# Kernel tuning notes

Hardware: AMD Instinct MI355X
Metric: run time of the kernel (lower is better)

## Reference

```python
import math
import jax, jax.numpy as jnp
from jax import lax

D_MODEL = 1024
BATCH = 8
SEQ = 2048
DEPTH = 1
DEC_BATCH = 16
DEC_SEQ = 2048

N_META = 16
SSM_HEADS = 16
SSM_HEAD_DIM = 64
D_SSM = SSM_HEADS * SSM_HEAD_DIM
SSM_GROUPS = 2
HEADS_PER_GROUP = SSM_HEADS // SSM_GROUPS
D_STATE = 128
D_CONV = 5
D_CONV_CH = D_SSM + 2 * SSM_GROUPS * D_STATE
CHUNK = 128
META_PAD = CHUNK - N_META
MLA_HEADS = 8
QK_NOPE_DIM = 64
QK_ROPE_DIM = 32
V_HEAD_DIM = 64
Q_LORA_RANK = 384
KV_LORA_RANK = 256
D_ATTN = MLA_HEADS * V_HEAD_DIM
ROPE_THETA = 10000.0
Q_BLOCK = 128
D_MIX = D_SSM + D_ATTN
SPLIT_Z = D_SSM
SPLIT_XBC = SPLIT_Z + D_CONV_CH
SPLIT_DT = SPLIT_XBC + 2 * SSM_HEADS
SPLIT_CQ = SPLIT_DT + Q_LORA_RANK
SPLIT_CKV = SPLIT_CQ + KV_LORA_RANK
D_IN_PROJ = SPLIT_CKV + QK_ROPE_DIM
PEER_HEADS = 8
N_KEYS = 128
N_EXPERTS = N_KEYS * N_KEYS
PEER_TOPK = 16
D_KEY = 256
D_SUBKEY = D_KEY // 2
PEER_BLOCK = 256
DEEPNORM_ALPHA = (2.0 * DEPTH) ** 0.25
DEEPNORM_BETA = (8.0 * DEPTH) ** -0.25
EPS = 1e-5


def layer_norm(x, g, b):
    xf = x.astype(jnp.float32)
    mu = jnp.mean(xf, -1, keepdims=True)
    var = jnp.mean(jnp.square(xf - mu), -1, keepdims=True)
    return ((xf - mu) * lax.rsqrt(var + EPS) * g.astype(jnp.float32) + b.astype(jnp.float32)).astype(x.dtype)


def rms_norm(x, g):
    xf = x.astype(jnp.float32)
    ms = jnp.mean(jnp.square(xf), -1, keepdims=True)
    return (xf * lax.rsqrt(ms + EPS) * g.astype(jnp.float32)).astype(x.dtype)


def depthwise_conv(x, w, bias):
    c = x.shape[-1]
    y = lax.conv_general_dilated(x, w[:, None, :].astype(x.dtype), window_strides=(1,),
                                 padding=[(D_CONV // 2, D_CONV // 2)],
                                 dimension_numbers=("NWC", "WIO", "NWC"), feature_group_count=c)
    return y + bias.astype(x.dtype)


def segsum(a):
    t = a.shape[-1]
    cs = jnp.cumsum(a, -1)
    d = cs[..., :, None] - cs[..., None, :]
    mask = jnp.tril(jnp.ones((t, t), dtype=bool))
    return jnp.where(mask, d, -jnp.inf)


def ssd_chunked(xdt, da, bm, cm):
    b, lp = xdt.shape[:2]
    nc = lp // CHUNK
    x = xdt.reshape(b, nc, CHUNK, SSM_GROUPS, HEADS_PER_GROUP, SSM_HEAD_DIM)
    bc = bm.reshape(b, nc, CHUNK, SSM_GROUPS, D_STATE)
    cc = cm.reshape(b, nc, CHUNK, SSM_GROUPS, D_STATE)
    a = da.reshape(b, nc, CHUNK, SSM_GROUPS, HEADS_PER_GROUP).transpose(0, 3, 4, 1, 2)
    a_cs = jnp.cumsum(a, -1)
    lmat = jnp.exp(segsum(a))
    cb = jnp.einsum("bclgn,bcsgn->bcgls", cc, bc)
    y_diag = jnp.einsum("bcgls,bghcls,bcsghp->bclghp", cb, lmat, x)
    decay_states = jnp.exp(a_cs[..., -1:] - a_cs)
    states = jnp.einsum("bclgn,bghcl,bclghp->bcghpn", bc, decay_states, x)
    states = jnp.concatenate([jnp.zeros_like(states[:, :1]), states], axis=1)
    a_last = jnp.pad(a_cs[..., -1], ((0, 0), (0, 0), (0, 0), (1, 0)))
    chunk_decay = jnp.exp(segsum(a_last))
    new_states = jnp.einsum("bghzc,bcghpn->bzghpn", chunk_decay, states)
    prev_states = new_states[:, :-1]
    y_off = jnp.einsum("bclgn,bcghpn,bghcl->bclghp", cc, prev_states, jnp.exp(a_cs))
    return (y_diag + y_off).reshape(b, lp, SSM_GROUPS, HEADS_PER_GROUP, SSM_HEAD_DIM)


def rope_tables(pos):
    half = QK_ROPE_DIM // 2
    inv = ROPE_THETA ** (-jnp.arange(half, dtype=jnp.float32) / half)
    ang = pos[:, None] * inv[None, :]
    return jnp.cos(ang), jnp.sin(ang)


def apply_rope(x, cos, sin):
    x1, x2 = jnp.split(x, 2, axis=-1)
    return jnp.concatenate([x1 * cos - x2 * sin, x1 * sin + x2 * cos], -1).astype(x.dtype)


def block_attention(q_nope, q_rope, k_nope, k_rope, v):
    b, l, h, _ = q_nope.shape
    nb = -(-l // Q_BLOCK)
    pad = nb * Q_BLOCK - l

    def to_blocks(t):
        t = jnp.pad(t, ((0, 0), (0, pad), (0, 0), (0, 0)))
        return t.reshape(b, nb, Q_BLOCK, h, t.shape[-1]).transpose(1, 0, 2, 3, 4)

    scale = 1.0 / math.sqrt(QK_NOPE_DIM + QK_ROPE_DIM)

    def one_block(qb):
        qn, qr = qb
        s = jnp.einsum("bqhd,bkhd->bhqk", qn, k_nope) + jnp.einsum("bqhr,bkr->bhqk", qr, k_rope)
        pr = jax.nn.softmax(s.astype(jnp.float32) * scale, axis=-1)
        return jnp.einsum("bhqk,bkhd->bqhd", pr.astype(v.dtype), v)

    o = lax.map(one_block, (to_blocks(q_nope), to_blocks(q_rope)))
    return o.transpose(1, 0, 2, 3, 4).reshape(b, nb * Q_BLOCK, h, V_HEAD_DIM)[:, :l]


def pad_front(t):
    return jnp.pad(t, [(0, 0), (META_PAD, 0)] + [(0, 0)] * (t.ndim - 2))


def hybrid_mixer(h, pos, p):
    b, l, _ = h.shape
    proj = h @ p["w_in"]
    z = proj[..., :SPLIT_Z]
    xbc = proj[..., SPLIT_Z:SPLIT_XBC]
    dt_raw = proj[..., SPLIT_XBC:SPLIT_DT].astype(jnp.float32)
    c_q = proj[..., SPLIT_DT:SPLIT_CQ]
    c_kv = proj[..., SPLIT_CQ:SPLIT_CKV]
    k_rope = proj[..., SPLIT_CKV:]

    xbc = jax.nn.silu(depthwise_conv(xbc, p["conv_w"], p["conv_b"]))
    xs = xbc[..., :D_SSM].reshape(b, l, SSM_GROUPS, HEADS_PER_GROUP, SSM_HEAD_DIM)
    bm = xbc[..., D_SSM:D_SSM + SSM_GROUPS * D_STATE].reshape(b, l, SSM_GROUPS, D_STATE)
    cm = xbc[..., D_SSM + SSM_GROUPS * D_STATE:].reshape(b, l, SSM_GROUPS, D_STATE)
    gh = (SSM_GROUPS, HEADS_PER_GROUP)
    dt_f = jax.nn.softplus(dt_raw[..., :SSM_HEADS] + p["dt_bias_fwd"].astype(jnp.float32)).reshape(b, l, *gh)
    dt_b = jax.nn.softplus(dt_raw[..., SSM_HEADS:] + p["dt_bias_bwd"].astype(jnp.float32)).reshape(b, l, *gh)
    a_f = -jnp.exp(p["a_log_fwd"].astype(jnp.float32)).reshape(gh)
    a_b = -jnp.exp(p["a_log_bwd"].astype(jnp.float32)).reshape(gh)
    xs_p, bm_p, cm_p = pad_front(xs), pad_front(bm), pad_front(cm)
    dt_f_p, dt_b_p = pad_front(dt_f), pad_front(dt_b)
    y_f = ssd_chunked(xs_p * dt_f_p[..., None], dt_f_p * a_f, bm_p, cm_p)
    flip = lambda t: jnp.flip(t, axis=1)
    y_b = flip(ssd_chunked(flip(xs_p * dt_b_p[..., None]), flip(dt_b_p * a_b), flip(bm_p), flip(cm_p)))
    y = (y_f + y_b)[:, META_PAD:] + p["d_skip"].astype(jnp.float32).reshape(*gh, 1) * xs
    y = y.reshape(b, l, D_SSM).astype(h.dtype)
    y_ssm = rms_norm(y * jax.nn.silu(z), p["ssm_norm_g"])

    q = (rms_norm(c_q, p["q_norm_g"]) @ p["w_uq"]).reshape(b, l, MLA_HEADS, QK_NOPE_DIM + QK_ROPE_DIM)
    kv = (rms_norm(c_kv, p["kv_norm_g"]) @ p["w_ukv"]).reshape(b, l, MLA_HEADS, QK_NOPE_DIM + V_HEAD_DIM)
    cos, sin = rope_tables(pos)
    q_nope = q[..., :QK_NOPE_DIM]
    q_rope = apply_rope(q[..., QK_NOPE_DIM:], cos[:, None, :], sin[:, None, :])
    k_nope = kv[..., :QK_NOPE_DIM]
    v = kv[..., QK_NOPE_DIM:]
    k_rope = apply_rope(k_rope, cos, sin)
    o = block_attention(q_nope, q_rope, k_nope, k_rope, v).reshape(b, l, D_ATTN)
    y_attn = rms_norm(o.astype(h.dtype), p["attn_norm_g"])

    return jnp.concatenate([y_ssm, y_attn], axis=-1) @ p["w_out"]


def peer_ffn(h, p):
    b, l, d = h.shape
    t = b * l
    nblk = -(-t // PEER_BLOCK)
    xt = jnp.pad(h.reshape(t, d), ((0, nblk * PEER_BLOCK - t), (0, 0))).reshape(nblk, PEER_BLOCK, d)
    w_q, sub_keys, u_tab, v_tab = p["peer_w_query"], p["peer_sub_keys"], p["peer_u"], p["peer_v"]

    def block(xb):
        q = (xb @ w_q).reshape(PEER_BLOCK, PEER_HEADS, 2, D_SUBKEY)
        s1 = jnp.einsum("thd,hnd->thn", q[:, :, 0], sub_keys[0]).astype(jnp.float32)
        s2 = jnp.einsum("thd,hnd->thn", q[:, :, 1], sub_keys[1]).astype(jnp.float32)
        v1, i1 = lax.top_k(s1, PEER_TOPK)
        v2, i2 = lax.top_k(s2, PEER_TOPK)
        cand = (v1[..., :, None] + v2[..., None, :]).reshape(PEER_BLOCK, PEER_HEADS, PEER_TOPK * PEER_TOPK)
        cidx = (i1[..., :, None] * N_KEYS + i2[..., None, :]).reshape(PEER_BLOCK, PEER_HEADS, PEER_TOPK * PEER_TOPK)
        top_s, sel = lax.top_k(cand, PEER_TOPK)
        experts = jnp.take_along_axis(cidx, sel, axis=-1)
        g = jax.nn.softmax(top_s, axis=-1)
        u = jnp.take(u_tab, experts, axis=0)
        act = jax.nn.gelu(jnp.einsum("thkd,td->thk", u, xb).astype(jnp.float32), approximate=False)
        ve = jnp.take(v_tab, experts, axis=0)
        return jnp.einsum("thk,thkd->td", (g * act).astype(ve.dtype), ve)

    out = lax.map(block, xt).reshape(nblk * PEER_BLOCK, d)[:t]
    return out.reshape(b, l, d).astype(h.dtype)


def encode(x, meta_tokens, ln_in_g, ln_in_b, layer_params):
    b, s, _ = x.shape
    meta = jnp.broadcast_to(meta_tokens.astype(x.dtype)[None], (b, N_META, D_MODEL))
    h = layer_norm(jnp.concatenate([meta, x], axis=1), ln_in_g, ln_in_b)
    pos = jnp.arange(s + N_META, dtype=jnp.float32)
    for li in range(DEPTH):
        p = {k: w[li] for k, w in layer_params.items()}
        h = layer_norm(DEEPNORM_ALPHA * h + hybrid_mixer(h, pos, p), p["ln1_g"], p["ln1_b"])
        h = layer_norm(DEEPNORM_ALPHA * h + peer_ffn(h, p), p["ln2_g"], p["ln2_b"])
    return h[:, N_META:]


def setup_inputs(seed: int = 0) -> dict:
    key = jax.random.key(seed)
    ks = jax.random.split(key, 32)
    nrm = lambda k, shape, s: jax.random.normal(k, shape, jnp.float32) * s
    gain = lambda k, n: 1.0 + 0.02 * jax.random.normal(k, (DEPTH, n), jnp.float32)
    bias = lambda k, n: 0.02 * jax.random.normal(k, (DEPTH, n), jnp.float32)

    def dt_bias(k):
        dt = jnp.exp(jax.random.uniform(k, (DEPTH, SSM_HEADS), jnp.float32, math.log(1e-3), math.log(1e-1)))
        return dt + jnp.log(-jnp.expm1(-dt))

    return {
        "x_prompt": jax.random.normal(ks[0], (BATCH, SEQ, D_MODEL), jnp.float32),
        "x_sample": jax.random.normal(ks[1], (DEC_BATCH, DEC_SEQ, D_MODEL), jnp.float32),
# ... rest of the reference not shown
```

## Files before the change

kernel.hip:

```cpp
#include <hip/hip_runtime.h>
#include <hip/hip_cooperative_groups.h>
#include <cstdio>
#include <cstdint>
namespace cg = cooperative_groups;

typedef unsigned short bf16_t;
typedef short bf16x8 __attribute__((ext_vector_type(8)));
typedef float f32x4 __attribute__((ext_vector_type(4)));
typedef float f32x16 __attribute__((ext_vector_type(16)));
typedef unsigned u32x4 __attribute__((ext_vector_type(4)));
typedef unsigned u32x2 __attribute__((ext_vector_type(2)));

#define NTHREADS 512
#define LAS __attribute__((address_space(3)))
constexpr int DM = 1024;
constexpr int NSEQ = 24, SEQ = 2048, NMETA = 16, LSEQ = 2064;
constexpr int TX = NSEQ * SEQ;
constexpr int TM = TX + NMETA;
constexpr int TP = 49408;
constexpr int LP = 2176, NCH = 17, MPAD = 112;
constexpr int DINP = 3328;
constexpr float EPS = 1e-5f;
constexpr float ALPHA = 1.189207115002721f;
constexpr size_t LDS_BYTES = 160 * 1024;
// ... 82 lines not shown
      int k = i >> 7, d = i & 127;
      wq_s[i] = p.peer_wq[(size_t)(k0 + k) * 2048 + hj2 * 128 + d];
    }
    for (int i = phase_tid(); i < 128 * 128; i += NTHREADS) {
      int n = i >> 7, d = i & 127;
      sk_s[n * 129 + d] = skp[i];
    }
    __syncthreads();
    const int n = phase_tid() & 127, kq = phase_tid() >> 7;
    float acc[8];
#pragma unroll
    for (int i = 0; i < 8; ++i) acc[i] = 0.f;
    for (int d = 0; d < 128; ++d) {
      float s = sk_s[n * 129 + d];
#pragma unroll
      for (int i = 0; i < 8; ++i) acc[i] += wq_s[(kq * 8 + i) * 128 + d] * s;
    }
    u32x4 v;
    v[0] = pk_bf16(acc[0], acc[1]); v[1] = pk_bf16(acc[2], acc[3]);
    v[2] = pk_bf16(acc[4], acc[5]); v[3] = pk_bf16(acc[6], acc[7]);
    *(u32x4*)(p.WpT + (size_t)(hj2 * 128 + n) * 1024 + k0 + kq * 8) = v;
  }
}

__device__ void ln_in_phase(const Params& p) {
  const int lane = phase_tid() & 63, wid = phase_tid() >> 6;
  const int stride = gridDim.x * 8;
  auto src_of = [&](int row) -> const float* {
    return row < 8 * SEQ ? p.x_prompt + (size_t)row * DM : row < TX ? p.x_sample + (size_t)(row - 8 * SEQ) * DM : p.meta + (size_t)(row - TX) * DM;
  };
  int row = blockIdx.x * 8 + wid;
  f32x4 nx[4];
  if (row < TM) { const float* sp = src_of(row);
#pragma unroll
    for (int c = 0; c < 4; ++c) nx[c] = *(const f32x4*)(sp + c * 256 + lane * 4); }
  for (; row < TP; row += stride) {
    bf16_t* dst = p.h0 + (size_t)row * DM;
    if (row >= TM) {
      u32x4 zv = {0u, 0u, 0u, 0u};
      *(u32x4*)(dst + lane * 8) = zv; *(u32x4*)(dst + 512 + lane * 8) = zv;
      continue;
    }
    float v[16];
#pragma unroll
    for (int c = 0; c < 4; ++c)
#pragma unroll
      for (int j = 0; j < 4; ++j) v[c * 4 + j] = nx[c][j];
    if (row + stride < TM) { const float* sp = src_of(row + stride);
#pragma unroll
      for (int c = 0; c < 4; ++c) nx[c] = *(const f32x4*)(sp + c * 256 + lane * 4); }
    float s = 0.f;
#pragma unroll
    for (int j = 0; j < 16; ++j) s += v[j];
    const float mu = wave_sum(s) * (1.f / DM);
    float s2 = 0.f;
#pragma unroll
    for (int j = 0; j < 16; ++j) { float d = v[j] - mu; s2 += d * d; }
    const float rstd = rsqrtf(wave_sum(s2) * (1.f / DM) + EPS);
#pragma unroll
    for (int c = 0; c < 4; ++c) {
      const f32x4 g = *(const f32x4*)(p.ln_in_g + c * 256 + lane * 4), bb = *(const f32x4*)(p.ln_in_b + c * 256 + lane * 4);
      float o[4];
#pragma unroll
      for (int j = 0; j < 4; ++j) o[j] = (v[c * 4 + j] - mu) * rstd * g[j] + bb[j];
      *(u32x2*)(dst + c * 256 + lane * 4) = (u32x2){pk_bf16(o[0], o[1]), pk_bf16(o[2], o[3])};
    }
  }
}

__device__ __forceinline__ u32x4 pack8(const float (&v)[8]) {
  u32x4 w;
  w[0] = pk_bf16(v[0], v[1]); w[1] = pk_bf16(v[2], v[3]); w[2] = pk_bf16(v[4], v[5]); w[3] = pk_bf16(v[6], v[7]);
  return w;
}
__device__ __forceinline__ unsigned fkey(float f) {
  unsigned u = __float_as_uint(f);
  return u ^ (((unsigned)((int)u >> 31)) | 0x80000000u);
}
__device__ __forceinline__ float keyf(unsigned k) {
  unsigned u = (k & 0x80000000u) ? (k ^ 0x80000000u) : ~k;
  return __uint_as_float(u);
}
__device__ __forceinline__ void sort16_desc(unsigned (&v)[16]) {
  { unsigned _h = max(v[0], v[1]); v[1] = min(v[0], v[1]); v[0] = _h; }
  { unsigned _h = max(v[2], v[3]); v[2] = min(v[2], v[3]); v[3] = _h; }
  { unsigned _h = max(v[4], v[5]); v[5] = min(v[4], v[5]); v[4] = _h; }
  { unsigned _h = max(v[6], v[7]); v[6] = min(v[6], v[7]); v[7] = _h; }
  { unsigned _h = max(v[8], v[9]); v[9] = min(v[8], v[9]); v[8] = _h; }
  { unsigned _h = max(v[10], v[11]); v[10] = min(v[10], v[11]); v[11] = _h; }
  { unsigned _h = max(v[12], v[13]); v[13] = min(v[12], v[13]); v[12] = _h; }
  { unsigned _h = max(v[14], v[15]); v[14] = min(v[14], v[15]); v[15] = _h; }
  { unsigned _h = max(v[0], v[2]); v[2] = min(v[0], v[2]); v[0] = _h; }
  { unsigned _h = max(v[1], v[3]); v[3] = min(v[1], v[3]); v[1] = _h; }
  { unsigned _h = max(v[4], v[6]); v[4] = min(v[4], v[6]); v[6] = _h; }
  { unsigned _h = max(v[5], v[7]); v[5] = min(v[5], v[7]); v[7] = _h; }
  { unsigned _h = max(v[8], v[10]); v[10] = min(v[8], v[10]); v[8] = _h; }
  { unsigned _h = max(v[9], v[11]); v[11] = min(v[9], v[11]); v[9] = _h; }
  { unsigned _h = max(v[12], v[14]); v[12] = min(v[12], v[14]); v[14] = _h; }
  { unsigned _h = max(v[13], v[15]); v[13] = min(v[13], v[15]); v[15] = _h; }
  { unsigned _h = max(v[0], v[1]); v[1] = min(v[0], v[1]); v[0] = _h; }
  { unsigned _h = max(v[2], v[3]); v[3] = min(v[2], v[3]); v[2] = _h; }
  { unsigned _h = max(v[4], v[5]); v[4] = min(v[4], v[5]); v[5] = _h; }
  { unsigned _h = max(v[6], v[7]); v[6] = min(v[6], v[7]); v[7] = _h; }
  { unsigned _h = max(v[8], v[9]); v[9] = min(v[8], v[9]); v[8] = _h; }
  { unsigned _h = max(v[10], v[11]); v[11] = min(v[10], v[11]); v[10] = _h; }
  { unsigned _h = max(v[12], v[13]); v[12] = min(v[12], v[13]); v[13] = _h; }
  { unsigned _h = max(v[14], v[15]); v[14] = min(v[14], v[15]); v[15] = _h; }
  { unsigned _h = max(v[0], v[4]); v[4] = min(v[0], v[4]); v[0] = _h; }
  { unsigned _h = max(v[1], v[5]); v[5] = min(v[1], v[5]); v[1] = _h; }
  { unsigned _h = max(v[2], v[6]); v[6] = min(v[2], v[6]); v[2] = _h; }
  { unsigned _h = max(v[3], v[7]); v[7] = min(v[3], v[7]); v[3] = _h; }
  { unsigned _h = max(v[8], v[12]); v[8] = min(v[8], v[12]); v[12] = _h; }
  { unsigned _h = max(v[9], v[13]); v[9] = min(v[9], v[13]); v[13] = _h; }
  { unsigned _h = max(v[10], v[14]); v[10] = min(v[10], v[14]); v[14] = _h; }
  { unsigned _h = max(v[11], v[15]); v[11] = min(v[11], v[15]); v[15] = _h; }
  { unsigned _h = max(v[0], v[2]); v[2] = min(v[0], v[2]); v[0] = _h; }
  { unsigned _h = max(v[1], v[3]); v[3] = min(v[1], v[3]); v[1] = _h; }
  { unsigned _h = max(v[4], v[6]); v[6] = min(v[4], v[6]); v[4] = _h; }
  { unsigned _h = max(v[5], v[7]); v[7] = min(v[5], v[7]); v[5] = _h; }
  { unsigned _h = max(v[8], v[10]); v[8] = min(v[8], v[10]); v[10] = _h; }
  { unsigned _h = max(v[9], v[11]); v[9] = min(v[9], v[11]); v[11] = _h; }
  { unsigned _h = max(v[12], v[14]); v[12] = min(v[12], v[14]); v[14] = _h; }
  { unsigned _h = max(v[13], v[15]); v[13] = min(v[13], v[15]); v[15] = _h; }
  { unsigned _h = max(v[0], v[1]); v[1] = min(v[0], v[1]); v[0] = _h; }
  { unsigned _h = max(v[2], v[3]); v[3] = min(v[2], v[3]); v[2] = _h; }
  { unsigned _h = max(v[4], v[5]); v[5] = min(v[4], v[5]); v[4] = _h; }
  { unsigned _h = max(v[6], v[7]); v[7] = min(v[6], v[7]); v[6] = _h; }
  { unsigned _h = max(v[8], v[9]); v[8] = min(v[8], v[9]); v[9] = _h; }
  { unsigned _h = max(v[10], v[11]); v[10] = min(v[10], v[11]); v[11] = _h; }
  { unsigned _h = max(v[12], v[13]); v[12] = min(v[12], v[13]); v[13] = _h; }
  { unsigned _h = max(v[14], v[15]); v[14] = min(v[14], v[15]); v[15] = _h; }
  { unsigned _h = max(v[0], v[8]); v[8] = min(v[0], v[8]); v[0] = _h; }
  { unsigned _h = max(v[1], v[9]); v[9] = min(v[1], v[9]); v[1] = _h; }
  { unsigned _h = max(v[2], v[10]); v[10] = min(v[2], v[10]); v[2] = _h; }
  { unsigned _h = max(v[3], v[11]); v[11] = min(v[3], v[11]); v[3] = _h; }
  { unsigned _h = max(v[4], v[12]); v[12] = min(v[4], v[12]); v[4] = _h; }
  { unsigned _h = max(v[5], v[13]); v[13] = min(v[5], v[13]); v[5] = _h; }
  { unsigned _h = max(v[6], v[14]); v[14] = min(v[6], v[14]); v[6] = _h; }
  { unsigned _h = max(v[7], v[15]); v[15] = min(v[7], v[15]); v[7] = _h; }
  { unsigned _h = max(v[0], v[4]); v[4] = min(v[0], v[4]); v[0] = _h; }
  { unsigned _h = max(v[1], v[5]); v[5] = min(v[1], v[5]); v[1] = _h; }
  { unsigned _h = max(v[2], v[6]); v[6] = min(v[2], v[6]); v[2] = _h; }
  { unsigned _h = max(v[3], v[7]); v[7] = min(v[3], v[7]); v[3] = _h; }
  { unsigned _h = max(v[8], v[12]); v[12] = min(v[8], v[12]); v[8] = _h; }
  { unsigned _h = max(v[9], v[13]); v[13] = min(v[9], v[13]); v[9] = _h; }
  { unsigned _h = max(v[10], v[14]); v[14] = min(v[10], v[14]); v[10] = _h; }
  { unsigned _h = max(v[11], v[15]); v[15] = min(v[11], v[15]); v[11] = _h; }
  { unsigned _h = max(v[0], v[2]); v[2] = min(v[0], v[2]); v[0] = _h; }
  { unsigned _h = max(v[1], v[3]); v[3] = min(v[1], v[3]); v[1] = _h; }
  { unsigned _h = max(v[4], v[6]); v[6] = min(v[4], v[6]); v[4] = _h; }
  { unsigned _h = max(v[5], v[7]); v[7] = min(v[5], v[7]); v[5] = _h; }
  { unsigned _h = max(v[8], v[10]); v[10] = min(v[8], v[10]); v[8] = _h; }
  { unsigned _h = max(v[9], v[11]); v[11] = min(v[9], v[11]); v[9] = _h; }
  { unsigned _h = max(v[12], v[14]); v[14] = min(v[12], v[14]); v[12] = _h; }
  { unsigned _h = max(v[13], v[15]); v[15] = min(v[13], v[15]); v[13] = _h; }
  { unsigned _h = max(v[0], v[1]); v[1] = min(v[0], v[1]); v[0] = _h; }
  { unsigned _h = max(v[2], v[3]); v[3] = min(v[2], v[3]); v[2] = _h; }
  { unsigned _h = max(v[4], v[5]); v[5] = min(v[4], v[5]); v[4] = _h; }
  { unsigned _h = max(v[6], v[7]); v[7] = min(v[6], v[7]); v[6] = _h; }
  { unsigned _h = max(v[8], v[9]); v[9] = min(v[8], v[9]); v[8] = _h; }
  { unsigned _h = max(v[10], v[11]); v[11] = min(v[10], v[11]); v[10] = _h; }
  { unsigned _h = max(v[12], v[13]); v[13] = min(v[12], v[13]); v[12] = _h; }
  { unsigned _h = max(v[14], v[15]); v[15] = min(v[14], v[15]); v[14] = _h; }
}
__device__ __forceinline__ void merge16_desc(unsigned (&v)[16], const unsigned (&o)[16]) {
  v[0] = max(v[0], o[15]);
  v[1] = max(v[1], o[14]);
  v[2] = max(v[2], o[13]);
  v[3] = max(v[3], o[12]);
  v[4] = max(v[4], o[11]);
  v[5] = max(v[5], o[10]);
  v[6] = max(v[6], o[9]);
  v[7] = max(v[7], o[8]);
  v[8] = max(v[8], o[7]);
  v[9] = max(v[9], o[6]);
  v[10] = max(v[10], o[5]);
  v[11] = max(v[11], o[4]);
  v[12] = max(v[12], o[3]);
  v[13] = max(v[13], o[2]);
  v[14] = max(v[14], o[1]);
  v[15] = max(v[15], o[0]);
  { unsigned _h = max(v[0], v[8]); v[8] = min(v[0], v[8]); v[0] = _h; }
  { unsigned _h = max(v[1], v[9]); v[9] = min(v[1], v[9]); v[1] = _h; }
  { unsigned _h = max(v[2], v[10]); v[10] = min(v[2], v[10]); v[2] = _h; }
  { unsigned _h = max(v[3], v[11]); v[11] = min(v[3], v[11]); v[3] = _h; }
  { unsigned _h = max(v[4], v[12]); v[12] = min(v[4], v[12]); v[4] = _h; }
  { unsigned _h = max(v[5], v[13]); v[13] = min(v[5], v[13]); v[5] = _h; }
  { unsigned _h = max(v[6], v[14]); v[14] = min(v[6], v[14]); v[6] = _h; }
  { unsigned _h = max(v[7], v[15]); v[15] = min(v[7], v[15]); v[7] = _h; }
  { unsigned _h = max(v[0], v[4]); v[4] = min(v[0], v[4]); v[0] = _h; }
  { unsigned _h = max(v[1], v[5]); v[5] = min(v[1], v[5]); v[1] = _h; }
  { unsigned _h = max(v[2], v[6]); v[6] = min(v[2], v[6]); v[2] = _h; }
  { unsigned _h = max(v[3], v[7]); v[7] = min(v[3], v[7]); v[3] = _h; }
  { unsigned _h = max(v[8], v[12]); v[12] = min(v[8], v[12]); v[8] = _h; }
  { unsigned _h = max(v[9], v[13]); v[13] = min(v[9], v[13]); v[9] = _h; }
  { unsigned _h = max(v[10], v[14]); v[14] = min(v[10], v[14]); v[10] = _h; }
  { unsigned _h = max(v[11], v[15]); v[15] = min(v[11], v[15]); v[11] = _h; }
  { unsigned _h = max(v[0], v[2]); v[2] = min(v[0], v[2]); v[0] = _h; }
  { unsigned _h = max(v[1], v[3]); v[3] = min(v[1], v[3]); v[1] = _h; }
  { unsigned _h = max(v[4], v[6]); v[6] = min(v[4], v[6]); v[4] = _h; }
  { unsigned _h = max(v[5], v[7]); v[7] = min(v[5], v[7]); v[5] = _h; }
  { unsigned _h = max(v[8], v[10]); v[10] = min(v[8], v[10]); v[8] = _h; }
  { unsigned _h = max(v[9], v[11]); v[11] = min(v[9], v[11]); v[9] = _h; }
  { unsigned _h = max(v[12], v[14]); v[14] = min(v[12], v[14]); v[12] = _h; }
  { unsigned _h = max(v[13], v[15]); v[15] = min(v[13], v[15]); v[13] = _h; }
  { unsigned _h = max(v[0], v[1]); v[1] = min(v[0], v[1]); v[0] = _h; }
  { unsigned _h = max(v[2], v[3]); v[3] = min(v[2], v[3]); v[2] = _h; }
  { unsigned _h = max(v[4], v[5]); v[5] = min(v[4], v[5]); v[4] = _h; }
  { unsigned _h = max(v[6], v[7]); v[7] = min(v[6], v[7]); v[6] = _h; }
  { unsigned _h = max(v[8], v[9]); v[9] = min(v[8], v[9]); v[8] = _h; }
  { unsigned _h = max(v[10], v[11]); v[11] = min(v[10], v[11]); v[10] = _h; }
  { unsigned _h = max(v[12], v[13]); v[13] = min(v[12], v[13]); v[12] = _h; }
  { unsigned _h = max(v[14], v[15]); v[15] = min(v[14], v[15]); v[14] = _h; }
}
#define TOPK_INSERT_FROM(V, X, J0) { _Pragma("unroll") for (int _j = (J0); _j < 16; ++_j) { unsigned _hi = max(V[_j], X); X = min(V[_j], X); V[_j] = _hi; } }
#define TOPK_INSERT(V, X) { _Pragma("unroll") for (int _j = 0; _j < 16; ++_j) { unsigned _hi = max(V[_j], X); X = min(V[_j], X); V[_j] = _hi; } }

namespace pg8 {
constexpr int BM = 256, BK = 64, HALF = 128, HTB = HALF * BK * 2, STAGE_BYTES = 8 * HTB, NXCD = 8, WGM = 8;
__device__ __forceinline__ int lds_byte(int r, int c) { const int st = (r >> 4) * 2 + (c >> 5), rr = r & 15, cc = c & 31, ob = rr * 64 + cc * 2; return st * 1024 + (ob ^ (((ob >> 9) & 1) << 5)); }
__device__ __forceinline__ void stage_rc(int b, int& R, int& C) { const int st = b / 1024, sb = b % 1024, swz = sb ^ (((sb >> 9) & 1) << 5); R = (st >> 1) * 16 + swz / 64; C = (st & 1) * 32 + (swz % 64) / 2; }
__device__ __forceinline__ int perm32(int rho) { const int n = rho >> 4, i = rho & 15; return 8 * (i >> 2) + 4 * n + (i & 3); }
struct Unit { int pm, pn; };
struct Gemm { const bf16_t* A; const bf16_t* Bt; int M, N, K; };
struct StaticOrder {
  int nM, nN, nwg, G, c;
  __device__ void init(int M, int N, int G_, int c_) { nM = M / BM; nN = N / BM; nwg = nM * nN; G = G_; c = c_; }
  __device__ bool next(int i, Unit& u) const {
    const long L = (long)i * G + c; if (L >= nwg) return false;
    int wgid = (int)L; { const int q = nwg / NXCD, r = nwg % NXCD, xcd = wgid % NXCD, off = wgid / NXCD; wgid = (xcd < r ? xcd * (q + 1) : r * (q + 1) + (xcd - r) * q) + off; }
    const int nig = WGM * nN, gid = wgid / nig, fm = gid * WGM, gsz = (nM - fm) < WGM ? (nM - fm) : WGM;
    u.pm = fm + ((wgid % nig) % gsz); u.pn = (wgid % nig) / gsz; return true;
  }
  __device__ __forceinline__ void a_ready(const Unit&) const {}
  __device__ __forceinline__ void done(const Unit&) const {}
};
template <class Epi, class Sched>
__device__ __forceinline__ void gemm_phase(LAS unsigned char* lds, const Gemm g, const Sched& S, const Epi& E) {
  const int tid = phase_tid(), wid = __builtin_amdgcn_readfirstlane(tid >> 6), lane = tid & 63, wr = wid >> 2, wc = wid & 3, fr = lane & 15, fq = lane >> 4;
  const int K = g.K, nt = K / BK;
  unsigned voffA[2], voffB[2];
#pragma unroll
  for (int i = 0; i < 2; ++i) { int R, C; stage_rc(tid * 16 + i * 8192, R, C); const int Rb = Epi::PERM ? ((R & ~31) + perm32(R & 31)) : R;
    voffA[i] = (unsigned)(R * K + C) * 2u; voffB[i] = (unsigned)(Rb * K + C) * 2u; }
  const size_t kstep = (size_t)(BK * 2);
  const size_t hstep = (size_t)HALF * K * 2;
// ... 124 lines not shown
#pragma unroll
        for (int bj = 0; bj < 2; ++bj) {
          const size_t o = off + bj * HALF;
          const u32x4 h = *(const u32x4*)(h0 + o);
          const f32x4 v0 = acc[ai][bj][m][0], v1 = acc[ai][bj][m][1];
          u32x4 w;
          w[0] = pk_bf16(v0[0] + ALPHA * bflo(h[0]), v0[1] + ALPHA * bfhi(h[0]));
          w[1] = pk_bf16(v0[2] + ALPHA * bflo(h[1]), v0[3] + ALPHA * bfhi(h[1]));
          w[2] = pk_bf16(v1[0] + ALPHA * bflo(h[2]), v1[1] + ALPHA * bfhi(h[2]));
          w[3] = pk_bf16(v1[2] + ALPHA * bflo(h[3]), v1[3] + ALPHA * bfhi(h[3]));
          *(u32x4*)(pre + o) = w;
        }
      }
  }
};
struct OneUnit {
  Unit u;
  __device__ bool next(int i, Unit& o) const { if (i) return false; o = u; return true; }
  __device__ __forceinline__ void a_ready(const Unit&) const {}
  __device__ __forceinline__ void done(const Unit&) const {}
};
struct EpiPeerScore {
  static constexpr bool PERM = false, AFTER_DRAIN = true;
  unsigned short* experts; float* gates;
  static constexpr int LDC = 260;
  __device__ void fused(const f32x4 (&acc)[2][2][4][2], const Unit& u, int wr, int wc, int fr, int fq, char* smem) const {
    float* Ct = (float*)smem;
    unsigned char* ibase = (unsigned char*)smem + 128 * LDC * 4;
    const int tid = phase_tid();
    const int row = tid >> 2, j = (tid >> 1) & 1, half = tid & 1;
#pragma unroll
    for (int ai = 0; ai < 2; ++ai) {
#pragma unroll
      for (int bj = 0; bj < 2; ++bj)
#pragma unroll
        for (int m = 0; m < 4; ++m)
#pragma unroll
          for (int n = 0; n < 2; ++n)
            *(f32x4*)(Ct + (wr * 64 + m * 16 + fr) * LDC + bj * 128 + wc * 32 + n * 16 + 4 * fq) = acc[ai][bj][m][n];
      lds_barrier();
      unsigned v[16];
      const float* rowp = Ct + row * LDC + j * 128 + half * 64;
#pragma unroll
      for (int grp = 0; grp < 4; ++grp) {
        unsigned o[16];
#pragma unroll
        for (int c4 = 0; c4 < 4; ++c4) {
          f32x4 sv = *(const f32x4*)(rowp + grp * 16 + c4 * 4);
#pragma unroll
          for (int k = 0; k < 4; ++k) o[c4 * 4 + k] = (fkey(sv[k]) & ~127u) | (unsigned)(127 - (half * 64 + grp * 16 + c4 * 4 + k));
        }
        sort16_desc(o);
        if (grp == 0) {
#pragma unroll
          for (int k = 0; k < 16; ++k) v[k] = o[k];
        } else merge16_desc(v, o);
      }
      {
        unsigned o[16];
#pragma unroll
        for (int k = 0; k < 16; ++k) o[k] = __shfl_xor(v[k], 1);
        merge16_desc(v, o);
      }
      unsigned w[16];
#pragma unroll
      for (int k = 0; k < 16; ++k) w[k] = __shfl_xor(v[k], 2);
      unsigned v0[16], v1[16];
#pragma unroll
      for (int k = 0; k < 16; ++k) { unsigned a0 = v[k], b0 = w[k]; asm volatile("" : "+v"(a0), "+v"(b0)); v0[k] = j ? b0 : a0; v1[k] = j ? a0 : b0; }
      unsigned char* ib = ibase + row * 32;
      if ((tid & 3) == 0) {
#pragma unroll
        for (int q4 = 0; q4 < 4; ++q4) {
          unsigned x0 = 0u, x1 = 0u;
#pragma unroll
          for (int k = 0; k < 4; ++k) { x0 |= (127u - (v0[q4 * 4 + k] & 127u)) << (8 * k); x1 |= (127u - (v1[q4 * 4 + k] & 127u)) << (8 * k); }
          ((unsigned*)ib)[q4] = x0; ((unsigned*)ib)[4 + q4] = x1;
        }
      }
      float f1[16], f2[16];
#pragma unroll
      for (int k = 0; k < 16; ++k) { f1[k] = keyf(v0[k] & ~127u); f2[k] = keyf(v1[k] & ~127u); }
      unsigned c[16];
#pragma unroll
      for (int k = 0; k < 16; ++k) c[k] = 0u;
#pragma unroll
      for (int a = 0; a < 16; ++a)
#pragma unroll
        for (int b = 0; b < 16; ++b)
          if ((a + 1) * (b + 1) <= 16) {
            unsigned x = (fkey(f1[a] + f2[b]) & ~255u) | (unsigned)(255 - (a * 16 + b));
            TOPK_INSERT_FROM(c, x, (a + 1) * (b + 1) - 1);
          }
      float e[16];
      const float mx = keyf(c[0] & ~255u);
      float sum = 0.f;
#pragma unroll
      for (int k = 0; k < 16; ++k) { e[k] = __expf(keyf(c[k] & ~255u) - mx); sum += e[k]; }
      const float inv = 1.f / sum;
      asm volatile("s_waitcnt lgkmcnt(0)" ::: "memory");
      const int qd = tid & 3;
      const size_t idx = ((size_t)(u.pm * BM + ai * HALF + row) * 8 + u.pn) * 16 + qd * 4;
      unsigned ew[2]; float gt[4];
#pragma unroll
      for (int k = 0; k < 4; ++k) {
        unsigned k0 = c[k], k1 = c[4 + k], k2 = c[8 + k], k3 = c[12 + k]; float e0 = e[k], e1 = e[4 + k], e2 = e[8 + k], e3 = e[12 + k];
        asm volatile("" : "+v"(k0), "+v"(k1), "+v"(k2), "+v"(k3), "+v"(e0), "+v"(e1), "+v"(e2), "+v"(e3));
        const unsigned key = qd == 0 ? k0 : qd == 1 ? k1 : qd == 2 ? k2 : k3;
        const float ev = qd == 0 ? e0 : qd == 1 ? e1 : qd == 2 ? e2 : e3;
        const unsigned ab = 255u - (key & 255u);
        const unsigned ex = (unsigned)ib[ab >> 4] * 128u + (unsigned)ib[16 + (ab & 15)];
        if (k & 1) ew[k >> 1] |= ex << 16; else ew[k >> 1] = ex;
        gt[k] = ev * inv;
      }
      *(u32x2*)(experts + idx) = (u32x2){ew[0], ew[1]};
      *(f32x4*)(gates + idx) = (f32x4){gt[0], gt[1], gt[2], gt[3]};
      lds_barrier();
    }
  }
};
template <class Epi>
__device__ __forceinline__ void run_drained(char* smem, const bf16_t* A, const bf16_t* Bt, int M, int N, int K, const Epi& E) {
  StaticOrder S; S.init(M, N, gridDim.x, blockIdx.x);
  for (int i = 0;; ++i) {
    Unit u; if (!S.next(i, u)) break;
    gemm_phase((LAS unsigned char*)smem, Gemm{A, Bt, M, N, K}, OneUnit{u}, E);
  }
}
template <class Epi>
__device__ __forceinline__ void run(char* smem, const bf16_t* A, const bf16_t* Bt, int M, int N, int K, const Epi& E) {
  StaticOrder S; S.init(M, N, gridDim.x, blockIdx.x);
  gemm_phase((LAS unsigned char*)smem, Gemm{A, Bt, M, N, K}, S, E);
}
}

__device__ void conv_phase(const Params& p, char* smem) {
  bf16_t* raw = (bf16_t*)smem;
  const int tid = phase_tid();
  u32x4 rr_[3];
  auto gload = [&](int item) {
    const int cb = item % 24, c = (item / 24) % NCH, seq = item / (24 * NCH);
#pragma unroll
    for (int j = 0; j < 3; ++j) {
      const int i = tid + j * NTHREADS;
      const int rr = i >> 3, k8 = i & 7;
      const int pos = c * 128 - 2 + rr - MPAD;
      u32x4 v = {0u, 0u, 0u, 0u};
      if (i < 132 * 8 && pos >= 0 && pos < LSEQ) v = *(const u32x4*)(p.xbc_raw + (size_t)row_of(seq, pos) * 1536 + cb * 64 + k8 * 8);
      rr_[j] = v;
    }
  };
  if ((int)blockIdx.x < NSEQ * NCH * 24) gload(blockIdx.x);
  for (int item = blockIdx.x; item < NSEQ * NCH * 24; item += gridDim.x) {
    const int cb = item % 24, c = (item / 24) % NCH, seq = item / (24 * NCH);
    __syncthreads();
#pragma unroll
    for (int j = 0; j < 3; ++j) {
      const int i = tid + j * NTHREADS;
      if (i < 132 * 8) *(u32x4*)(raw + (i >> 3) * 64 + (i & 7) * 8) = rr_[j];
    }
    __syncthreads();
    if (item + (int)gridDim.x < NSEQ * NCH * 24) gload(item + gridDim.x);
    const int ch = tid & 63, l0 = (tid >> 6) * 16;
    const int gch = cb * 64 + ch;
    float w[5];
#pragma unroll
    for (int k = 0; k < 5; ++k) w[k] = p.conv_w[k * 1536 + gch];
    const float bias = p.conv_b[gch];
    float win[20];
#pragma unroll
    for (int i = 0; i < 20; ++i) win[i] = bf2f(raw[(l0 + i) * 64 + ch]);
    float o[16];
#pragma unroll
    for (int i = 0; i < 16; ++i) {
      float a = bias;
#pragma unroll
// ... 1222 lines not shown
```

Baseline: 2.942 ms.

## Split PEER product-key candidate top-k across four lanes with shuffle merges

Rather than each lane running a sequential insertion top-k over all pair candidates (a+1)(b+1)<=16, the candidate set is partitioned across the four lanes of a quad. Each lane computes up to 13 candidates, sorts them with a smaller 16-input sorting network, then combines with two xor-shuffle bitonic merges. The sort16 network is also replaced with a shorter variant. This is meant to cut per-lane VALU work in the PEER routing stage, at the cost of cross-lane shuffles and the risk of an incorrect hand-written candidate partition or sort network.

After: 2.907 ms. Within noise of the previous version (-1.2%).

```diff
diff --git a/kernel.hip b/kernel.hip
--- a/kernel.hip
+++ b/kernel.hip
@@ -188,86 +188,66 @@
   return __uint_as_float(u);
 }
 __device__ __forceinline__ void sort16_desc(unsigned (&v)[16]) {
-  { unsigned _h = max(v[0], v[1]); v[1] = min(v[0], v[1]); v[0] = _h; }
-  { unsigned _h = max(v[2], v[3]); v[2] = min(v[2], v[3]); v[3] = _h; }
-  { unsigned _h = max(v[4], v[5]); v[5] = min(v[4], v[5]); v[4] = _h; }
-  { unsigned _h = max(v[6], v[7]); v[6] = min(v[6], v[7]); v[7] = _h; }
-  { unsigned _h = max(v[8], v[9]); v[9] = min(v[8], v[9]); v[8] = _h; }
-  { unsigned _h = max(v[10], v[11]); v[10] = min(v[10], v[11]); v[11] = _h; }
-  { unsigned _h = max(v[12], v[13]); v[13] = min(v[12], v[13]); v[12] = _h; }
-  { unsigned _h = max(v[14], v[15]); v[14] = min(v[14], v[15]); v[15] = _h; }
-  { unsigned _h = max(v[0], v[2]); v[2] = min(v[0], v[2]); v[0] = _h; }
-  { unsigned _h = max(v[1], v[3]); v[3] = min(v[1], v[3]); v[1] = _h; }
-  { unsigned _h = max(v[4], v[6]); v[4] = min(v[4], v[6]); v[6] = _h; }
-  { unsigned _h = max(v[5], v[7]); v[5] = min(v[5], v[7]); v[7] = _h; }
-  { unsigned _h = max(v[8], v[10]); v[10] = min(v[8], v[10]); v[8] = _h; }
-  { unsigned _h = max(v[9], v[11]); v[11] = min(v[9], v[11]); v[9] = _h; }
-  { unsigned _h = max(v[12], v[14]); v[12] = min(v[12], v[14]); v[14] = _h; }
-  { unsigned _h = max(v[13], v[15]); v[13] = min(v[13], v[15]); v[15] = _h; }
-  { unsigned _h = max(v[0], v[1]); v[1] = min(v[0], v[1]); v[0] = _h; }
-  { unsigned _h = max(v[2], v[3]); v[3] = min(v[2], v[3]); v[2] = _h; }
-  { unsigned _h = max(v[4], v[5]); v[4] = min(v[4], v[5]); v[5] = _h; }
-  { unsigned _h = max(v[6], v[7]); v[6] = min(v[6], v[7]); v[7] = _h; }
-  { unsigned _h = max(v[8], v[9]); v[9] = min(v[8], v[9]); v[8] = _h; }
-  { unsigned _h = max(v[10], v[11]); v[11] = min(v[10], v[11]); v[10] = _h; }
-  { unsigned _h = max(v[12], v[13]); v[12] = min(v[12], v[13]); v[13] = _h; }
-  { unsigned _h = max(v[14], v[15]); v[14] = min(v[14], v[15]); v[15] = _h; }
-  { unsigned _h = max(v[0], v[4]); v[4] = min(v[0], v[4]); v[0] = _h; }
-  { unsigned _h = max(v[1], v[5]); v[5] = min(v[1], v[5]); v[1] = _h; }
-  { unsigned _h = max(v[2], v[6]); v[6] = min(v[2], v[6]); v[2] = _h; }
-  { unsigned _h = max(v[3], v[7]); v[7] = min(v[3], v[7]); v[3] = _h; }
-  { unsigned _h = max(v[8], v[12]); v[8] = min(v[8], v[12]); v[12] = _h; }
-  { unsigned _h = max(v[9], v[13]); v[9] = min(v[9], v[13]); v[13] = _h; }
-  { unsigned _h = max(v[10], v[14]); v[10] = min(v[10], v[14]); v[14] = _h; }
-  { unsigned _h = max(v[11], v[15]); v[11] = min(v[11], v[15]); v[15] = _h; }
-  { unsigned _h = max(v[0], v[2]); v[2] = min(v[0], v[2]); v[0] = _h; }
-  { unsigned _h = max(v[1], v[3]); v[3] = min(v[1], v[3]); v[1] = _h; }
-  { unsigned _h = max(v[4], v[6]); v[6] = min(v[4], v[6]); v[4] = _h; }
-  { unsigned _h = max(v[5], v[7]); v[7] = min(v[5], v[7]); v[5] = _h; }
-  { unsigned _h = max(v[8], v[10]); v[8] = min(v[8], v[10]); v[10] = _h; }
-  { unsigned _h = max(v[9], v[11]); v[9] = min(v[9], v[11]); v[11] = _h; }
-  { unsigned _h = max(v[12], v[14]); v[12] = min(v[12], v[14]); v[14] = _h; }
-  { unsigned _h = max(v[13], v[15]); v[13] = min(v[13], v[15]); v[15] = _h; }
+  { unsigned _h = max(v[0], v[13]); v[13] = min(v[0], v[13]); v[0] = _h; }
+  { unsigned _h = max(v[1], v[12]); v[12] = min(v[1], v[12]); v[1] = _h; }
+  { unsigned _h = max(v[2], v[15]); v[15] = min(v[2], v[15]); v[2] = _h; }
+  { unsigned _h = max(v[3], v[14]); v[14] = min(v[3], v[14]); v[3] = _h; }
+  { unsigned _h = max(v[4], v[8]); v[8] = min(v[4], v[8]); v[4] = _h; }
+  { unsigned _h = max(v[5], v[6]); v[6] = min(v[5], v[6]); v[5] = _h; }
+  { unsigned _h = max(v[7], v[11]); v[11] = min(v[7], v[11]); v[7] = _h; }
+  { unsigned _h = max(v[9], v[10]); v[10] = min(v[9], v[10]); v[9] = _h; }
+  { unsigned _h = max(v[0], v[5]); v[5] = min(v[0], v[5]); v[0] = _h; }
+  { unsigned _h = max(v[1], v[7]); v[7] = min(v[1], v[7]); v[1] = _h; }
+  { unsigned _h = max(v[2], v[9]); v[9] = min(v[2], v[9]); v[2] = _h; }
+  { unsigned _h = max(v[3], v[4]); v[4] = min(v[3], v[4]); v[3] = _h; }
+  { unsigned _h = max(v[6], v[13]); v[13] = min(v[6], v[13]); v[6] = _h; }
+  { unsigned _h = max(v[8], v[14]); v[14] = min(v[8], v[14]); v[8] = _h; }
+  { unsigned _h = max(v[10], v[15]); v[15] = min(v[10], v[15]); v[10] = _h; }
+  { unsigned _h = max(v[11], v[12]); v[12] = min(v[11], v[12]); v[11] = _h; }
   { unsigned _h = max(v[0], v[1]); v[1] = min(v[0], v[1]); v[0] = _h; }
   { unsigned _h = max(v[2], v[3]); v[3] = min(v[2], v[3]); v[2] = _h; }
   { unsigned _h = max(v[4], v[5]); v[5] = min(v[4], v[5]); v[4] = _h; }
-  { unsigned _h = max(v[6], v[7]); v[7] = min(v[6], v[7]); v[6] = _h; }
-  { unsigned _h = max(v[8], v[9]); v[8] = min(v[8], v[9]); v[9] = _h; }
-  { unsigned _h = max(v[10], v[11]); v[10] = min(v[10], v[11]); v[11] = _h; }
-  { unsigned _h = max(v[12], v[13]); v[12] = min(v[12], v[13]); v[13] = _h; }
-  { unsigned _h = max(v[14], v[15]); v[14] = min(v[14], v[15]); v[15] = _h; }
-  { unsigned _h = max(v[0], v[8]); v[8] = min(v[0], v[8]); v[0] = _h; }
-  { unsigned _h = max(v[1], v[9]); v[9] = min(v[1], v[9]); v[1] = _h; }
-  { unsigned _h = max(v[2], v[10]); v[10] = min(v[2], v[10]); v[2] = _h; }
-  { unsigned _h = max(v[3], v[11]); v[11] = min(v[3], v[11]); v[3] = _h; }
-  { unsigned _h = max(v[4], v[12]); v[12] = min(v[4], v[12]); v[4] = _h; }
-  { unsigned _h = max(v[5], v[13]); v[13] = min(v[5], v[13]); v[5] = _h; }
-  { unsigned _h = max(v[6], v[14]); v[14] = min(v[6], v[14]); v[6] = _h; }
-  { unsigned _h = max(v[7], v[15]); v[15] = min(v[7], v[15]); v[7] = _h; }
-  { unsigned _h = max(v[0], v[4]); v[4] = min(v[0], v[4]); v[0] = _h; }
-  { unsigned _h = max(v[1], v[5]); v[5] = min(v[1], v[5]); v[1] = _h; }
-  { unsigned _h = max(v[2], v[6]); v[6] = min(v[2], v[6]); v[2] = _h; }
-  { unsigned _h = max(v[3], v[7]); v[7] = min(v[3], v[7]); v[3] = _h; }
-  { unsigned _h = max(v[8], v[12]); v[12] = min(v[8], v[12]); v[8] = _h; }
-  { unsigned _h = max(v[9], v[13]); v[13] = min(v[9], v[13]); v[9] = _h; }
-  { unsigned _h = max(v[10], v[14]); v[14] = min(v[10], v[14]); v[10] = _h; }
-  { unsigned _h = max(v[11], v[15]); v[15] = min(v[11], v[15]); v[11] = _h; }
+  { unsigned _h = max(v[6], v[8]); v[8] = min(v[6], v[8]); v[6] = _h; }
+  { unsigned _h = max(v[7], v[9]); v[9] = min(v[7], v[9]); v[7] = _h; }
+  { unsigned _h = max(v[10], v[11]); v[11] = min(v[10], v[11]); v[10] = _h; }
+  { unsigned _h = max(v[12], v[13]); v[13] = min(v[12], v[13]); v[12] = _h; }
+  { unsigned _h = max(v[14], v[15]); v[15] = min(v[14], v[15]); v[14] = _h; }
   { unsigned _h = max(v[0], v[2]); v[2] = min(v[0], v[2]); v[0] = _h; }
   { unsigned _h = max(v[1], v[3]); v[3] = min(v[1], v[3]); v[1] = _h; }
+  { unsigned _h = max(v[4], v[10]); v[10] = min(v[4], v[10]); v[4] = _h; }
+  { unsigned _h = max(v[5], v[11]); v[11] = min(v[5], v[11]); v[5] = _h; }
+  { unsigned _h = max(v[6], v[7]); v[7] = min(v[6], v[7]); v[6] = _h; }
+  { unsigned _h = max(v[8], v[9]); v[9] = min(v[8], v[9]); v[8] = _h; }
+  { unsigned _h = max(v[12], v[14]); v[14] = min(v[12], v[14]); v[12] = _h; }
+  { unsigned _h = max(v[13], v[15]); v[15] = min(v[13], v[15]); v[13] = _h; }
+  { unsigned _h = max(v[1], v[2]); v[2] = min(v[1], v[2]); v[1] = _h; }
+  { unsigned _h = max(v[3], v[12]); v[12] = min(v[3], v[12]); v[3] = _h; }
   { unsigned _h = max(v[4], v[6]); v[6] = min(v[4], v[6]); v[4] = _h; }
   { unsigned _h = max(v[5], v[7]); v[7] = min(v[5], v[7]); v[5] = _h; }
   { unsigned _h = max(v[8], v[10]); v[10] = min(v[8], v[10]); v[8] = _h; }
   { unsigned _h = max(v[9], v[11]); v[11] = min(v[9], v[11]); v[9] = _h; }
-  { unsigned _h = max(v[12], v[14]); v[14] = min(v[12], v[14]); v[12] = _h; }
-  { unsigned _h = max(v[13], v[15]); v[15] = min(v[13], v[15]); v[13] = _h; }
-  { unsigned _h = max(v[0], v[1]); v[1] = min(v[0], v[1]); v[0] = _h; }
-  { unsigned _h = max(v[2], v[3]); v[3] = min(v[2], v[3]); v[2] = _h; }
-  { unsigned _h = max(v[4], v[5]); v[5] = min(v[4], v[5]); v[4] = _h; }
+  { unsigned _h = max(v[13], v[14]); v[14] = min(v[13], v[14]); v[13] = _h; }
+  { unsigned _h = max(v[1], v[4]); v[4] = min(v[1], v[4]); v[1] = _h; }
+  { unsigned _h = max(v[2], v[6]); v[6] = min(v[2], v[6]); v[2] = _h; }
+  { unsigned _h = max(v[5], v[8]); v[8] = min(v[5], v[8]); v[5] = _h; }
+  { unsigned _h = max(v[7], v[10]); v[10] = min(v[7], v[10]); v[7] = _h; }
+  { unsigned _h = max(v[9], v[13]); v[13] = min(v[9], v[13]); v[9] = _h; }
+  { unsigned _h = max(v[11], v[14]); v[14] = min(v[11], v[14]); v[11] = _h; }
+  { unsigned _h = max(v[2], v[4]); v[4] = min(v[2], v[4]); v[2] = _h; }
+  { unsigned _h = max(v[3], v[6]); v[6] = min(v[3], v[6]); v[3] = _h; }
+  { unsigned _h = max(v[9], v[12]); v[12] = min(v[9], v[12]); v[9] = _h; }
+  { unsigned _h = max(v[11], v[13]); v[13] = min(v[11], v[13]); v[11] = _h; }
+  { unsigned _h = max(v[3], v[5]); v[5] = min(v[3], v[5]); v[3] = _h; }
+  { unsigned _h = max(v[6], v[8]); v[8] = min(v[6], v[8]); v[6] = _h; }
+  { unsigned _h = max(v[7], v[9]); v[9] = min(v[7], v[9]); v[7] = _h; }
+  { unsigned _h = max(v[10], v[12]); v[12] = min(v[10], v[12]); v[10] = _h; }
+  { unsigned _h = max(v[3], v[4]); v[4] = min(v[3], v[4]); v[3] = _h; }
+  { unsigned _h = max(v[5], v[6]); v[6] = min(v[5], v[6]); v[5] = _h; }
+  { unsigned _h = max(v[7], v[8]); v[8] = min(v[7], v[8]); v[7] = _h; }
+  { unsigned _h = max(v[9], v[10]); v[10] = min(v[9], v[10]); v[9] = _h; }
+  { unsigned _h = max(v[11], v[12]); v[12] = min(v[11], v[12]); v[11] = _h; }
   { unsigned _h = max(v[6], v[7]); v[7] = min(v[6], v[7]); v[6] = _h; }
   { unsigned _h = max(v[8], v[9]); v[9] = min(v[8], v[9]); v[8] = _h; }
-  { unsigned _h = max(v[10], v[11]); v[11] = min(v[10], v[11]); v[10] = _h; }
-  { unsigned _h = max(v[12], v[13]); v[13] = min(v[12], v[13]); v[12] = _h; }
-  { unsigned _h = max(v[14], v[15]); v[15] = min(v[14], v[15]); v[14] = _h; }
 }
 __device__ __forceinline__ void merge16_desc(unsigned (&v)[16], const unsigned (&o)[16]) {
   v[0] = max(v[0], o[15]);
@@ -558,16 +538,32 @@
 #pragma unroll
       for (int k = 0; k < 16; ++k) { f1[k] = keyf(v0[k] & ~127u); f2[k] = keyf(v1[k] & ~127u); }
       unsigned c[16];
-#pragma unroll
-      for (int k = 0; k < 16; ++k) c[k] = 0u;
-#pragma unroll
-      for (int a = 0; a < 16; ++a)
-#pragma unroll
-        for (int b = 0; b < 16; ++b)
-          if ((a + 1) * (b + 1) <= 16) {
-            unsigned x = (fkey(f1[a] + f2[b]) & ~255u) | (unsigned)(255 - (a * 16 + b));
-            TOPK_INSERT_FROM(c, x, (a + 1) * (b + 1) - 1);
-          }
+      {
+        const int qd_ = tid & 3;
+        const bool q1 = qd_ == 1, q2 = qd_ == 2, q3 = qd_ == 3;
+        { const float xa = f1[0], xb = (q3 ? f2[3] : (q2 ? f2[2] : (q1 ? f2[1] : f2[0]))); const unsigned tg = (q3 ? 252u : (q2 ? 253u : (q1 ? 254u : 255u))); c[0] = (fkey(xa + xb) & ~255u) | tg; }
+        { const float xa = f1[0], xb = (q3 ? f2[7] : (q2 ? f2[6] : (q1 ? f2[5] : f2[4]))); const unsigned tg = (q3 ? 248u : (q2 ? 249u : (q1 ? 250u : 251u))); c[1] = (fkey(xa + xb) & ~255u) | tg; }
+        { const float xa = f1[0], xb = (q3 ? f2[11] : (q2 ? f2[10] : (q1 ? f2[9] : f2[8]))); const unsigned tg = (q3 ? 244u : (q2 ? 245u : (q1 ? 246u : 247u))); c[2] = (fkey(xa + xb) & ~255u) | tg; }
+        { const float xa = f1[0], xb = (q3 ? f2[15] : (q2 ? f2[14] : (q1 ? f2[13] : f2[12]))); const unsigned tg = (q3 ? 240u : (q2 ? 241u : (q1 ? 242u : 243u))); c[3] = (fkey(xa + xb) & ~255u) | tg; }
+        { const float xa = f1[1], xb = (q3 ? f2[3] : (q2 ? f2[2] : (q1 ? f2[1] : f2[0]))); const unsigned tg = (q3 ? 236u : (q2 ? 237u : (q1 ? 238u : 239u))); c[4] = (fkey(xa + xb) & ~255u) | tg; }
+        { const float xa = f1[1], xb = (q3 ? f2[7] : (q2 ? f2[6] : (q1 ? f2[5] : f2[4]))); const unsigned tg = (q3 ? 232u : (q2 ? 233u : (q1 ? 234u : 235u))); c[5] = (fkey(xa + xb) & ~255u) | tg; }
+        { const float xa = f1[2], xb = (q3 ? f2[3] : (q2 ? f2[2] : (q1 ? f2[1] : f2[0]))); const unsigned tg = (q3 ? 220u : (q2 ? 221u : (q1 ? 222u : 223u))); c[6] = (fkey(xa + xb) & ~255u) | tg; }
+        { const float xa = (q3 ? f1[3] : (q2 ? f1[3] : (q1 ? f1[3] : f1[2]))), xb = (q3 ? f2[2] : (q2 ? f2[1] : (q1 ? f2[0] : f2[4]))); const unsigned tg = (q3 ? 205u : (q2 ? 206u : (q1 ? 207u : 219u))); c[7] = (fkey(xa + xb) & ~255u) | tg; }
+        { const float xa = (q3 ? f1[4] : (q2 ? f1[4] : (q1 ? f1[4] : f1[3]))), xb = (q3 ? f2[2] : (q2 ? f2[1] : (q1 ? f2[0] : f2[3]))); const unsigned tg = (q3 ? 189u : (q2 ? 190u : (q1 ? 191u : 204u))); c[8] = (fkey(xa + xb) & ~255u) | tg; }
+        { const float xa = (q3 ? f1[6] : (q2 ? f1[6] : f1[5])), xb = (q3 ? f2[1] : (q2 ? f2[0] : (q1 ? f2[1] : f2[0]))); const unsigned tg = (q3 ? 158u : (q2 ? 159u : (q1 ? 174u : 175u))); c[9] = (fkey(xa + xb) & ~255u) | tg; }
+        { const float xa = (q3 ? f1[9] : (q2 ? f1[8] : f1[7])), xb = (q3 ? f2[0] : (q2 ? f2[0] : (q1 ? f2[1] : f2[0]))); const unsigned tg = (q3 ? 111u : (q2 ? 127u : (q1 ? 142u : 143u))); c[10] = (fkey(xa + xb) & ~255u) | tg; }
+        { const float xa = (q3 ? f1[13] : (q2 ? f1[12] : (q1 ? f1[11] : f1[10]))), xb = f2[0]; const unsigned tg = (q3 ? 47u : (q2 ? 63u : (q1 ? 79u : 95u))); c[11] = (fkey(xa + xb) & ~255u) | tg; }
+        { const float xa = (q3 ? -3.0e38f : (q2 ? -3.0e38f : (q1 ? f1[15] : f1[14]))), xb = (q3 ? 0.f : (q2 ? 0.f : f2[0])); const unsigned tg = (q3 ? 0u : (q2 ? 0u : (q1 ? 15u : 31u))); c[12] = (fkey(xa + xb) & ~255u) | tg; }
+        c[13] = 0u; c[14] = 0u; c[15] = 0u;
+        sort16_desc(c);
+        unsigned o[16];
+#pragma unroll
+        for (int k = 0; k < 16; ++k) o[k] = __shfl_xor(c[k], 1);
+        merge16_desc(c, o);
+#pragma unroll
+        for (int k = 0; k < 16; ++k) o[k] = __shfl_xor(c[k], 2);
+        merge16_desc(c, o);
+      }
       float e[16];
       const float mx = keyf(c[0] & ~255u);
       float sum = 0.f;
```
